# Optimization experiments

Measured on AMD Instinct MI355X. Metric: run time of the kernel, lower is better.

The kernel has to match this reference:

```python
import math
import jax, jax.numpy as jnp
from jax import lax

D_MODEL = 1024
BATCH = 8
SEQ = 4096
DEPTH = 4

N_A_LAYERS = DEPTH // 2
N_B_LAYERS = DEPTH - N_A_LAYERS
D_FF = 4 * D_MODEL
NORM_EPS = 1e-6
NEG = -1e30

DIFF_HEAD_DIM = 64
DIFF_HEADS = D_MODEL // (2 * DIFF_HEAD_DIM)
Q_BLOCK = 128

REL_BUCKETS = 32
REL_MAX_DIST = 128
REL_HEADS = 2 * DIFF_HEADS

NSA_HEAD_DIM = 64
NSA_HEADS = D_MODEL // NSA_HEAD_DIM
NSA_KV_HEADS = 4
NSA_GROUP = NSA_HEADS // NSA_KV_HEADS
CMP_LEN = 32
CMP_STRIDE = 16
CMP_HIDDEN = 256
SLC_LEN = 64
SLC_TOPK = 16
SLC_FORCED_LOCAL = 2
FORCE_BONUS = 1e4
WINDOW = 512
NSA_Q_BLOCK = 32
NSA_IN_COLS = NSA_HEADS * NSA_HEAD_DIM + 3 * NSA_HEADS
KV_COLS = 6 * NSA_KV_HEADS * NSA_HEAD_DIM


def rms_norm(x, g):
    xf = x.astype(jnp.float32)
    y = xf * lax.rsqrt(jnp.mean(xf * xf, axis=-1, keepdims=True) + NORM_EPS)
    return (y * g.astype(jnp.float32)).astype(x.dtype)


def modulate(h, shift, scale):
    return h * (1 + scale) + shift


def t5_bucket(dist):
    n = jnp.maximum(dist, 0)
    max_exact = REL_BUCKETS // 2
    nf = jnp.maximum(n, 1).astype(jnp.float32)
    large = max_exact + (jnp.log(nf / max_exact) / math.log(REL_MAX_DIST / max_exact)
                         * (REL_BUCKETS - max_exact)).astype(jnp.int32)
    large = jnp.minimum(large, REL_BUCKETS - 1)
    return jnp.where(n < max_exact, n, large)


def squared_relu_mlp(h, w1, w2):
    return jnp.square(jax.nn.relu(h @ w1)) @ w2


def diff_attention(h, w_in, w_out, lam, subln, rel_bias, layer_idx):
    B, T, _ = h.shape
    H, d = DIFF_HEADS, DIFF_HEAD_DIM
    q, k, v = jnp.split(h @ w_in, 3, axis=-1)
    q = q.reshape(B, T, H, 2, d)
    k = k.reshape(B, T, H, 2, d)
    v = v.reshape(B, T, H, 2 * d)
    lam_init = 0.8 - 0.6 * math.exp(-0.3 * layer_idx)
    lf = lam.astype(jnp.float32)
    lam_full = jnp.exp(jnp.sum(lf[0] * lf[1])) - jnp.exp(jnp.sum(lf[2] * lf[3])) + lam_init
    bias_tab = rel_bias.reshape(REL_BUCKETS, H, 2).astype(jnp.float32)
    k_pos = jnp.arange(T)
    scale = d ** -0.5
    nblk = T // Q_BLOCK
    qb = q.reshape(B, nblk, Q_BLOCK, H, 2, d).transpose(1, 0, 2, 3, 4, 5)

    def block(args):
        qi, blk = args
        q_pos = blk * Q_BLOCK + jnp.arange(Q_BLOCK)
        dist = q_pos[:, None] - k_pos[None, :]
        bias = bias_tab[t5_bucket(dist)].transpose(2, 3, 0, 1)
        s = jnp.einsum('bqhmd,bkhmd->bhmqk', qi, k,
                       preferred_element_type=jnp.float32) * scale + bias[None]
        s = jnp.where((dist >= 0)[None, None, None], s, NEG)
        p = jax.nn.softmax(s, axis=-1)
        a = p[:, :, 0] - lam_full * p[:, :, 1]
        return jnp.einsum('bhqk,bkhe->bqhe', a.astype(v.dtype), v)

    o = lax.map(block, (qb, jnp.arange(nblk)))
    o = o.transpose(1, 0, 2, 3, 4).reshape(B, T, H, 2 * d)
    o = rms_norm(o, subln) * (1 - lam_init)
    return o.reshape(B, T, H * 2 * d) @ w_out


def nsa_shared_kv(h, w_kv, cmp_pos, cmp_w1, cmp_w2):
    B, T, _ = h.shape
    G, d = NSA_KV_HEADS, NSA_HEAD_DIM
    kv = (h @ w_kv).reshape(B, T, 6, G, d).transpose(2, 0, 3, 1, 4)
    n_cmp = (T - CMP_LEN) // CMP_STRIDE + 1
    idx = jnp.arange(n_cmp)[:, None] * CMP_STRIDE + jnp.arange(CMP_LEN)[None, :]
    blocks = kv[0:2][:, :, :, idx] + cmp_pos[:, None, None, None]
    flat = blocks.reshape(2, B, G, n_cmp, CMP_LEN * d)
    hid = jax.nn.gelu(jnp.einsum('sbgnf,sfh->sbgnh', flat, cmp_w1))
    cmp = jnp.einsum('sbgnh,shd->sbgnd', hid, cmp_w2)
    return (cmp[0], cmp[1], kv[2], kv[3], kv[4], kv[5])


def nsa_attention(h, w_in, w_out, rel_bias, k_cmp, v_cmp, k_slc, v_slc, k_win, v_win):
    B, T, _ = h.shape
    H, G, R, d = NSA_HEADS, NSA_KV_HEADS, NSA_GROUP, NSA_HEAD_DIM
    proj = h @ w_in
    q = proj[..., :H * d].reshape(B, T, G, R, d)
    gates = jax.nn.sigmoid(proj[..., H * d:].astype(jnp.float32)).reshape(B, T, G, R, 3)
    scale = d ** -0.5
    bias_tab = rel_bias.reshape(REL_BUCKETS, G, R).astype(jnp.float32)
    bias_tab_g = bias_tab.transpose(1, 0, 2)
    n_cmp = k_cmp.shape[2]
    n_slc = T // SLC_LEN
    top_k = min(SLC_TOPK, n_slc)
    cmp_start = jnp.arange(n_cmp) * CMP_STRIDE
    cmp_end = cmp_start + CMP_LEN - 1
    slc_start = jnp.arange(n_slc) * SLC_LEN
    overlap = ((cmp_start[:, None] < slc_start[None, :] + SLC_LEN)
               & (cmp_end[:, None] >= slc_start[None, :])).astype(jnp.float32)
    k_slc_blk = k_slc.reshape(B, G, n_slc, SLC_LEN, d)
    v_slc_blk = v_slc.reshape(B, G, n_slc, SLC_LEN, d)
    k_win_pad = jnp.pad(k_win, ((0, 0), (0, 0), (WINDOW, 0), (0, 0)))
    v_win_pad = jnp.pad(v_win, ((0, 0), (0, 0), (WINDOW, 0), (0, 0)))
    b_idx = jnp.arange(B)[:, None, None, None]
    g_idx = jnp.arange(G)[None, :, None, None]
    j_idx = jnp.arange(n_slc)
    in_offs = jnp.arange(SLC_LEN)
    nblk = T // NSA_Q_BLOCK
    qb = q.reshape(B, nblk, NSA_Q_BLOCK, G, R, d).transpose(1, 0, 2, 3, 4, 5)
    gb = gates.reshape(B, nblk, NSA_Q_BLOCK, G, R, 3).transpose(1, 0, 2, 3, 4, 5)

    def block(args):
        qi, gi, blk = args
        q_pos = blk * NSA_Q_BLOCK + jnp.arange(NSA_Q_BLOCK)
        s_c = jnp.einsum('bqgrd,bgnd->bgrqn', qi, k_cmp,
                         preferred_element_type=jnp.float32) * scale
        valid_c = cmp_end[None, :] <= q_pos[:, None]
        p_c = jax.nn.softmax(jnp.where(valid_c, s_c, NEG), axis=-1) * valid_c
        o_c = jnp.einsum('bgrqn,bgnd->bqgrd', p_c.astype(v_cmp.dtype), v_cmp)
        imp = jnp.einsum('bgrqn,nj->bgqj', p_c, overlap)
        q_blk = q_pos // SLC_LEN
        forced = (j_idx[None, :] == 0) | ((j_idx[None, :] <= q_blk[:, None])
                                          & (j_idx[None, :] > q_blk[:, None] - SLC_FORCED_LOCAL))
        imp = jnp.where(forced[None, None], FORCE_BONUS, imp)
        imp = jnp.where((j_idx[None, :] <= q_blk[:, None])[None, None], imp, NEG)
        _, sel = lax.top_k(imp, top_k)
        ks = k_slc_blk[b_idx, g_idx, sel].reshape(B, G, NSA_Q_BLOCK, top_k * SLC_LEN, d)
        vs = v_slc_blk[b_idx, g_idx, sel].reshape(B, G, NSA_Q_BLOCK, top_k * SLC_LEN, d)
        pos_s = (sel[..., None] * SLC_LEN + in_offs).reshape(B, G, NSA_Q_BLOCK, top_k * SLC_LEN)
        dist_s = q_pos[None, None, :, None] - pos_s
        bias_s = bias_tab_g[g_idx, t5_bucket(dist_s)].transpose(0, 1, 4, 2, 3)
        s_s = jnp.einsum('bqgrd,bgqkd->bgrqk', qi, ks,
                         preferred_element_type=jnp.float32) * scale + bias_s
        s_s = jnp.where((dist_s >= 0)[:, :, None], s_s, NEG)
        p_s = jax.nn.softmax(s_s, axis=-1)
        o_s = jnp.einsum('bgrqk,bgqkd->bqgrd', p_s.astype(vs.dtype), vs)
        start = blk * NSA_Q_BLOCK
        kw = lax.dynamic_slice_in_dim(k_win_pad, start, WINDOW + NSA_Q_BLOCK, axis=2)
        vw = lax.dynamic_slice_in_dim(v_win_pad, start, WINDOW + NSA_Q_BLOCK, axis=2)
        k_pos = start - WINDOW + jnp.arange(WINDOW + NSA_Q_BLOCK)
        dist_w = q_pos[:, None] - k_pos[None, :]
        valid_w = (dist_w >= 0) & (dist_w < WINDOW) & (k_pos[None, :] >= 0)
        bias_w = bias_tab[t5_bucket(dist_w)].transpose(2, 3, 0, 1)
        s_w = jnp.einsum('bqgrd,bgkd->bgrqk', qi, kw,
                         preferred_element_type=jnp.float32) * scale + bias_w[None]
        p_w = jax.nn.softmax(jnp.where(valid_w[None, None, None], s_w, NEG), axis=-1)
        o_w = jnp.einsum('bgrqk,bgkd->bqgrd', p_w.astype(vw.dtype), vw)
        o = gi[..., 0:1] * o_c + gi[..., 1:2] * o_s + gi[..., 2:3] * o_w
        return o.astype(qi.dtype)

    o = lax.map(block, (qb, gb, jnp.arange(nblk)))
    o = o.transpose(1, 0, 2, 3, 4, 5).reshape(B, T, H * d)
    return o @ w_out


def setup_inputs(seed: int = 0) -> dict:
    key = jax.random.key(seed)
    ks = jax.random.split(key, 24)
    f32 = jnp.float32
    D, d_a, d_n = D_MODEL, DIFF_HEAD_DIM, NSA_HEAD_DIM
    nrm = lambda k, shape, s: jax.random.normal(k, shape, f32) * s
    gain = lambda k, shape: 1.0 + 0.02 * jax.random.normal(k, shape, f32)
    return {
        "x": nrm(ks[0], (BATCH, SEQ, D), 1.0),
        "c": nrm(ks[1], (BATCH, D), 1.0),
        "rel_bias": nrm(ks[2], (REL_BUCKETS, REL_HEADS), 0.5),
        "ada_w": nrm(ks[3], (DEPTH, D, 6 * D), D ** -0.5),
        "ada_b": nrm(ks[4], (DEPTH, 6 * D), 0.02),
        "attn_norm": gain(ks[5], (DEPTH, D)),
        "mlp_norm": gain(ks[6], (DEPTH, D)),
        "mlp_w1": nrm(ks[7], (DEPTH, D, D_FF), D ** -0.5),
        "mlp_w2": nrm(ks[8], (DEPTH, D_FF, D), D_FF ** -0.5),
        "a_w_in": nrm(ks[9], (N_A_LAYERS, D, 3 * D), D ** -0.5),
        "a_w_out": nrm(ks[10], (N_A_LAYERS, D, D), D ** -0.5),
        "a_lambda": nrm(ks[11], (N_A_LAYERS, 4, d_a), 0.1),
        "a_subln": gain(ks[12], (N_A_LAYERS, 2 * d_a)),
        "kv_ada_w": nrm(ks[13], (D, 2 * D), D ** -0.5),
        "kv_ada_b": nrm(ks[14], (2 * D,), 0.02),
        "kv_norm": gain(ks[15], (D,)),
        "w_kv": nrm(ks[16], (D, KV_COLS), D ** -0.5),
        "cmp_pos": nrm(ks[17], (2, CMP_LEN, d_n), 0.1),
        "cmp_w1": nrm(ks[18], (2, CMP_LEN * d_n, CMP_HIDDEN), (CMP_LEN * d_n) ** -0.5),
        "cmp_w2": nrm(ks[19], (2, CMP_HIDDEN, d_n), CMP_HIDDEN ** -0.5),
        "b_w_in": nrm(ks[20], (N_B_LAYERS, D, NSA_IN_COLS), D ** -0.5),
        "b_w_out": nrm(ks[21], (N_B_LAYERS, D, D), D ** -0.5),
        "final_norm": gain(ks[22], (D,)),
    }


def reference(x, c, rel_bias, ada_w, ada_b, attn_norm, mlp_norm, mlp_w1, mlp_w2,
              a_w_in, a_w_out, a_lambda, a_subln, kv_ada_w, kv_ada_b, kv_norm, w_kv,
              cmp_pos, cmp_w1, cmp_w2, b_w_in, b_w_out, final_norm):
    c_act = jax.nn.silu(c)
    shared = None
    for layer in range(DEPTH):
        mod = (c_act @ ada_w[layer] + ada_b[layer])[:, None, :]
        sh_a, sc_a, gt_a, sh_m, sc_m, gt_m = jnp.split(mod, 6, axis=-1)
        h = modulate(rms_norm(x, attn_norm[layer]), sh_a, sc_a)
        if layer < N_A_LAYERS:
            mix = diff_attention(h, a_w_in[layer], a_w_out[layer], a_lambda[layer],
                                 a_subln[layer], rel_bias, layer)
        else:
            i = layer - N_A_LAYERS
            mix = nsa_attention(h, b_w_in[i], b_w_out[i], rel_bias, *shared)
        x = x + gt_a * mix
        h = modulate(rms_norm(x, mlp_norm[layer]), sh_m, sc_m)
        x = x + gt_m * squared_relu_mlp(h, mlp_w1[layer], mlp_w2[layer])
        if layer == N_A_LAYERS - 1:
            kv_mod = (c_act @ kv_ada_w + kv_ada_b)[:, None, :]
            sh_kv, sc_kv = jnp.split(kv_mod, 2, axis=-1)
            h_kv = modulate(rms_norm(x, kv_norm), sh_kv, sc_kv)
            shared = nsa_shared_kv(h_kv, w_kv, cmp_pos, cmp_w1, cmp_w2)
    return rms_norm(x, final_norm)
```

## Files before the change

kernel.hip:

```cpp
#include <hip/hip_runtime.h>
#include <hip/hip_cooperative_groups.h>
#include <cstdio>
#include <cstdint>
namespace cg = cooperative_groups;

#ifndef NDUP
#define NDUP 0
#endif
#ifndef USE_XCD_BAR
#define USE_XCD_BAR 1
#endif

#define LAS __attribute__((address_space(3)))
typedef unsigned short bf16_t;
typedef short bf16x8 __attribute__((ext_vector_type(8)));
typedef short s16x4 __attribute__((ext_vector_type(4)));
typedef float f32x4 __attribute__((ext_vector_type(4)));
typedef float f32x16 __attribute__((ext_vector_type(16)));
typedef unsigned u32x4 __attribute__((ext_vector_type(4)));
typedef unsigned u32x2 __attribute__((ext_vector_type(2)));
typedef float f32x2_t __attribute__((ext_vector_type(2)));
typedef __bf16 bf16x2_t __attribute__((ext_vector_type(2)));

__device__ __forceinline__ unsigned cvtpk(float lo, float hi) { f32x2_t v = {lo, hi}; bf16x2_t b = __builtin_convertvector(v, bf16x2_t); return __builtin_bit_cast(unsigned, b); }
__device__ __forceinline__ float bf2f(bf16_t v) { return __builtin_bit_cast(float, (unsigned)v << 16); }

constexpr int BATCH = 8, T = 4096, D = 1024, M = BATCH * T, FF = 4096;
constexpr int NQKV = 3072, NKV = 1536, NBIN = 1072, NBINP = 1280;
constexpr float NORM_EPS = 1e-6f;
constexpr float LOG2E = 1.4426950408889634f;
constexpr float SC2 = 0.125f * LOG2E;

constexpr size_t MiB = 1u << 20;
constexpr size_t WS_MOD = 0;
constexpr size_t WS_KVMOD = 4 * 8 * 6144 * 4;
constexpr size_t WS_BAR = 1 * MiB;
constexpr size_t WS_WQKV = 2 * MiB;
constexpr size_t WS_WAO = 14 * MiB;
constexpr size_t WS_W1 = 18 * MiB;
constexpr size_t WS_W2 = 50 * MiB;
constexpr size_t WS_WKV = 82 * MiB;
constexpr size_t WS_WBIN = 85 * MiB;
constexpr size_t WS_WBO = 90 * MiB;
constexpr size_t WS_WC1 = 94 * MiB;
constexpr size_t WS_XN = 96 * MiB;
constexpr size_t WS_BIG = 160 * MiB;
constexpr size_t WS_HID = 224 * MiB;
constexpr size_t WS_KV = 352 * MiB;
constexpr size_t WS_CMP = 448 * MiB;
constexpr size_t WS_O1 = 450 * MiB;
constexpr size_t WS_END = 482 * MiB;

namespace pg8 {
#define PG8_LAS __attribute__((address_space(3)))
constexpr int BM = 256, BK = 64, HALF = 128, HTB = HALF * BK * 2, STAGE_BYTES = 8 * HTB, NXCD = 8, WGM = 8;
__host__ __device__ __forceinline__ int lds_byte(int r, int c) { const int st = (r >> 4) * 2 + (c >> 5), rr = r & 15, cc = c & 31, ob = rr * 64 + cc * 2; return st * 1024 + (ob ^ (((ob >> 9) & 1) << 5)); }
__host__ __device__ __forceinline__ void stage_rc(int b, int& R, int& C) { const int st = b / 1024, sb = b % 1024, swz = sb ^ (((sb >> 9) & 1) << 5); R = (st >> 1) * 16 + swz / 64; C = (st & 1) * 32 + (swz % 64) / 2; }
__host__ __device__ __forceinline__ int perm32(int rho) { const int n = rho >> 4, i = rho & 15; return 8 * (i >> 2) + 4 * n + (i & 3); }

struct Unit { int pm, pn; };
struct Gemm { const bf16_t* A; const bf16_t* Bt; int M, N, K; };

struct Sched {
    int nM, nN, nwg, G, c, mode;
    __device__ void init(int M_, int N_, int G_, int c_, int mode_) { nM = M_ / BM; nN = N_ / BM; nwg = mode_ ? nM : nM * nN; G = G_; c = c_; mode = mode_; }
    __device__ bool next(int i, Unit& u) const {
        const long L = (long)i * G + c; if (L >= nwg) return false;
        if (mode == 1) { u.pm = (int)L; u.pn = (int)L >> 5; return true; }
        int wgid = (int)L; { const int q = nwg / NXCD, r = nwg % NXCD, xcd = wgid % NXCD, off = wgid / NXCD; wgid = (xcd < r ? xcd * (q + 1) : r * (q + 1) + (xcd - r) * q) + off; }
        const int nig = WGM * nN, gid = wgid / nig, fm = gid * WGM, gsz = (nM - fm) < WGM ? (nM - fm) : WGM;
        u.pm = fm + ((wgid % nig) % gsz); u.pn = (wgid % nig) / gsz; return true;
    }
    __device__ __forceinline__ void a_ready(const Unit&) const {}
    __device__ __forceinline__ void done(const Unit&) const {}
};

__device__ __forceinline__ float act_fn(float v, int act) {
    if (act == 1) { const float r = fmaxf(v, 0.f); return r * r; }
    if (act == 2) { const float u = 0.7978845608028654f * (v + 0.044715f * v * v * v); return v * __builtin_amdgcn_rcpf(1.f + __expf(-2.f * u)); }
    return v;
}
struct EpiStore {
    static constexpr bool PERM = true, AFTER_DRAIN = false;
    bf16_t* O; int ldc; int act; int fold; int qcols; int mode;
    __device__ __forceinline__ void operator()(const f32x4 (&acc)[2][2][4][2], const Unit& u, int wr, int wc, int fr, int fq) const {
        const int row0 = u.pm * BM + wr * 64 + fr; const int colt = fold ? 0 : u.pn * BM; const int cw = wc * 32 + 8 * fq;
        const float qs = (u.pn * BM < qcols) ? 0.18033688011112042f : 1.0f;
        const int b = (u.pm * BM) / T, t0 = (u.pm * BM) % T + wr * 64 + fr;
        size_t base[2]; size_t rstride;
        if (mode == 1 && colt >= 1024) {
            if (colt < 2048) { rstride = 64;
#pragma unroll
                for (int bj = 0; bj < 2; ++bj) { const int hd = (colt - 1024) / 128 + bj; base[bj] = (size_t)M * 1024 + ((size_t)((b * 8 + hd) * 2 + (cw >> 6)) * T + t0) * 64 + (cw & 63); } }
            else { rstride = 128;
#pragma unroll
                for (int bj = 0; bj < 2; ++bj) { const int hd = (colt - 2048) / 128 + bj; base[bj] = (size_t)2 * M * 1024 + ((size_t)(b * 8 + hd) * T + t0) * 128 + cw; } }
        } else if (mode == 2) { rstride = 64;
#pragma unroll
            for (int bj = 0; bj < 2; ++bj) { const int c2 = bj * 128 + cw; base[bj] = ((size_t)((u.pn * 8 + b) * 4 + (c2 >> 6)) * T + t0) * 64 + (c2 & 63); }
        } else { rstride = (size_t)ldc;
#pragma unroll
            for (int bj = 0; bj < 2; ++bj) base[bj] = (size_t)row0 * ldc + colt + cw + bj * HALF;
        }
#pragma unroll
        for (int ai = 0; ai < 2; ++ai)
#pragma unroll
            for (int m = 0; m < 4; ++m) { const size_t ro = (size_t)(ai * HALF + m * 16) * rstride;
#pragma unroll
                for (int bj = 0; bj < 2; ++bj) { f32x4 v0 = acc[ai][bj][m][0], v1 = acc[ai][bj][m][1];
                    if (act) {
#pragma unroll
                        for (int e = 0; e < 4; ++e) { v0[e] = act_fn(v0[e], act); v1[e] = act_fn(v1[e], act); } }
                    v0 = v0 * qs; v1 = v1 * qs;
                    u32x4 w; w.x = cvtpk(v0[0], v0[1]); w.y = cvtpk(v0[2], v0[3]); w.z = cvtpk(v1[0], v1[1]); w.w = cvtpk(v1[2], v1[3]);
                    *(u32x4*)(O + base[bj] + ro) = w; } }
    }
};
struct EpiResid {
    static constexpr bool PERM = false, AFTER_DRAIN = false;
    const float* base; float* out; const float* gate; int row_off;
    __device__ __forceinline__ void operator()(const f32x4 (&acc)[2][2][4][2], const Unit& u, int wr, int wc, int fr, int fq) const {
        const int rt = row_off + u.pm * BM; const int b = rt / T; const int row0 = rt + wr * 64 + fr; const int col0 = u.pn * BM + wc * 32 + 4 * fq;
        f32x4 gv[2][2];
#pragma unroll
        for (int bj = 0; bj < 2; ++bj)
#pragma unroll
            for (int n = 0; n < 2; ++n) gv[bj][n] = *(const f32x4*)(gate + (size_t)b * 6144 + col0 + bj * HALF + n * 16);
#pragma unroll
        for (int aim = 0; aim < 4; ++aim) { const int ai = aim >> 1, m0 = (aim & 1) * 2;
            f32x4 xin[2][2][2];
#pragma unroll
            for (int mm = 0; mm < 2; ++mm) { const size_t off = (size_t)(row0 + ai * HALF + (m0 + mm) * 16) * D + col0;
#pragma unroll
                for (int bj = 0; bj < 2; ++bj)
#pragma unroll
                    for (int n = 0; n < 2; ++n) xin[mm][bj][n] = *(const f32x4*)(base + off + bj * HALF + n * 16); }
            asm volatile("" ::: "memory");
#pragma unroll
            for (int mm = 0; mm < 2; ++mm) { const int m = m0 + mm; const size_t off = (size_t)(row0 + ai * HALF + m * 16) * D + col0;
#pragma unroll
                for (int bj = 0; bj < 2; ++bj)
#pragma unroll
                    for (int n = 0; n < 2; ++n) *(f32x4*)(out + off + bj * HALF + n * 16) = xin[mm][bj][n] + gv[bj][n] * acc[ai][bj][m][n]; }
            asm volatile("" ::: "memory");
        }
    }
};

template <class Epi, class SchedT, bool ALIGN_EPI = false, bool SP2 = false>
__device__ __forceinline__ void gemm_phase(PG8_LAS unsigned char* lds, const Gemm g, const SchedT& S, const Epi& E) {
    int tid_ = threadIdx.x; asm volatile("" : "+v"(tid_));
    const int tid = tid_, wid = __builtin_amdgcn_readfirstlane(tid >> 6), lane = tid & 63, wr = wid >> 2, wc = wid & 3, fr = lane & 15, fq = lane >> 4;
    const int K = g.K, nt = K / BK;
    unsigned voffA[2], voffB[2];
#pragma unroll
    for (int i = 0; i < 2; ++i) { int R, C; stage_rc(tid * 16 + i * 8192, R, C); const int Rb = Epi::PERM ? ((R & ~31) + perm32(R & 31)) : R;
        voffA[i] = (unsigned)(R * K + C) * 2u; voffB[i] = (unsigned)(Rb * K + C) * 2u; }
    const size_t kstep = (size_t)(BK * 2);
    const size_t hstep = (size_t)HALF * K * 2;
    const size_t tstep = 2 * hstep;
    const unsigned ldsw = (unsigned)wid * 1024u;
    const int aoff = lds_byte(wr * 64 + fr, fq * 8), boff = lds_byte(wc * 32 + fr, fq * 8);
#define PG8_SA(b, h) (((b) * 2 + (h)) * HTB)
#define PG8_SB(b, h) ((4 + (b) * 2 + (h)) * HTB)
#define PG8_STAGE(bufoff, gbase, voff) do { _Pragma("unroll") for (int _i = 0; _i < 2; ++_i) \
        __builtin_amdgcn_global_load_lds((const unsigned*)((const char*)(gbase) + (voff)[_i]), (PG8_LAS unsigned*)(lds + (bufoff) + ldsw + _i * 8192), 16, 0, 0); } while (0)
#define PG8_LDA(dst, b, h) do { _Pragma("unroll") for (int m = 0; m < 4; ++m) _Pragma("unroll") for (int k = 0; k < 2; ++k) dst[m][k] = *(const PG8_LAS bf16x8*)(lds + PG8_SA(b, h) + aoff + m * 2048 + k * 1024); } while (0)
#define PG8_LDB(dst, b, h) do { _Pragma("unroll") for (int n = 0; n < 2; ++n) _Pragma("unroll") for (int k = 0; k < 2; ++k) dst[n][k] = *(const PG8_LAS bf16x8*)(lds + PG8_SB(b, h) + boff + n * 2048 + k * 1024); } while (0)
#define PG8_MMA(ai, bj, At, Bt) do { __builtin_amdgcn_s_setprio(1); _Pragma("unroll") for (int m = 0; m < 4; ++m) _Pragma("unroll") for (int n = 0; n < 2; ++n) _Pragma("unroll") for (int k = 0; k < 2; ++k) \
        acc[ai][bj][m][n] = __builtin_amdgcn_mfma_f32_16x16x32_bf16(Bt[n][k], At[m][k], acc[ai][bj][m][n], 0, 0, 0); __builtin_amdgcn_s_setprio(0); } while (0)
#define PG8_WAIT_V(n) asm volatile("s_waitcnt vmcnt(" #n ")" ::: "memory")
#define PG8_WAIT_L(n) asm volatile("s_waitcnt lgkmcnt(" #n ")" ::: "memory")
#define PG8_BAR __builtin_amdgcn_s_barrier()
#define PG8_SCHED __builtin_amdgcn_sched_barrier(0)
    Unit cur, nxt; int ui = 0;
    if (!S.next(0, cur)) return;
    f32x4 acc[2][2][4][2];
#pragma unroll
    for (int a = 0; a < 2; ++a)
#pragma unroll
        for (int b = 0; b < 2; ++b)
#pragma unroll
// ... 432 lines not shown
#pragma unroll
          for (int e = 0; e < 3; ++e) gate[e] = __builtin_amdgcn_rcpf(1.f + __expf(-bf2f(pp[1024 + hq * 3 + e]))); }
        f32x16 ot[2]; ot[0] = f32x16{}; ot[1] = f32x16{};
        const int nmaxb = (t0 + 32) >> 4; const int nct = min(4, (nmaxb >> 6) + 1);
        const unsigned long long umc = (1ull << nct) - 1ull;
        const bf16_t* Kc = CMP + (size_t)((0 * 8 + b) * 4 + g) * 256 * 64;
        const bf16_t* Vc = CMP + (size_t)((1 * 8 + b) * 4 + g) * 256 * 64;
        const int nlim = min((qpos - 31) >> 4, 254);
        float mc = -1e30f, lc = 0.f;
        { int tid = tid0_; asm volatile("" : "+v"(tid)); const int lane = tid & 63, r32 = lane & 31, hh = lane >> 5; (void)r32; (void)hh;
        TILE_LOOP_BEGIN(1, umc, Kc, Vc, pc_, pc_)
            f32x16 sa, sb; qk_tile(sa, sb, qf, st + ATT_K0, lane);
            score_elem<false>(sa, sb, nlim - kt * 64 - hh * 4, 1 << 30, bt);
            const float mx = row_max32(sa, sb); const float mn = fmaxf(mc, mx);
            lc *= __builtin_amdgcn_exp2f(mc - mn); mc = mn;
            float sum = 0.f;
#pragma unroll
            for (int i = 0; i < 16; ++i) sum += __builtin_amdgcn_exp2f(sa[i] - mc) + __builtin_amdgcn_exp2f(sb[i] - mc);
            lc += sum;
        TILE_LOOP_END(1) }
        {
            const float lt = pair_sum(lc); const float invl = lt > 0.f ? __builtin_amdgcn_rcpf(lt) : 0.f;
            f32x16 oc[2]; oc[0] = f32x16{}; oc[1] = f32x16{};
            int tid = tid0_; asm volatile("" : "+v"(tid)); const int lane = tid & 63, r32 = lane & 31, hh = lane >> 5; (void)r32; (void)hh;
            LAS float* impr = IMP + (r * 64 + qh * 32 + r32) * 65;
            TILE_LOOP_BEGIN(1, umc, Kc, Vc, pc_, pc_)
                f32x16 sa, sb; qk_tile(sa, sb, qf, st + ATT_K0, lane);
                score_elem<false>(sa, sb, nlim - kt * 64 - hh * 4, 1 << 30, bt);
#pragma unroll
                for (int i = 0; i < 16; ++i) { sa[i] = __builtin_amdgcn_exp2f(sa[i] - mc) * invl; sb[i] = __builtin_amdgcn_exp2f(sb[i] - mc) * invl; }
#pragma unroll
                for (int kb = 0; kb < 2; ++kb)
#pragma unroll
                    for (int ig = 0; ig < 4; ++ig) { const int j = kt * 16 + kb * 8 + ig * 2 + hh;
                        const float g4 = kb ? ((sb[ig * 4] + sb[ig * 4 + 1]) + (sb[ig * 4 + 2] + sb[ig * 4 + 3])) : ((sa[ig * 4] + sa[ig * 4 + 1]) + (sa[ig * 4 + 2] + sa[ig * 4 + 3]));
                        impr[j] += g4; }
                asm volatile("s_waitcnt lgkmcnt(0)" ::: "memory");
#pragma unroll
                for (int kb = 0; kb < 2; ++kb)
#pragma unroll
                    for (int ig = 0; ig < 4; ++ig) { const int j = kt * 16 + kb * 8 + ig * 2 + hh;
                        impr[j + 1] += kb ? sb[ig * 4 + 3] : sa[ig * 4 + 3]; }
                asm volatile("s_waitcnt lgkmcnt(0)" ::: "memory");
                bf16x8 P[4];
                { u32x4 w0 = {cvtpk(sa[0], sa[1]), cvtpk(sa[2], sa[3]), cvtpk(sa[4], sa[5]), cvtpk(sa[6], sa[7])};
                  u32x4 w1 = {cvtpk(sa[8], sa[9]), cvtpk(sa[10], sa[11]), cvtpk(sa[12], sa[13]), cvtpk(sa[14], sa[15])};
                  u32x4 w2 = {cvtpk(sb[0], sb[1]), cvtpk(sb[2], sb[3]), cvtpk(sb[4], sb[5]), cvtpk(sb[6], sb[7])};
                  u32x4 w3 = {cvtpk(sb[8], sb[9]), cvtpk(sb[10], sb[11]), cvtpk(sb[12], sb[13]), cvtpk(sb[14], sb[15])};
                  P[0] = __builtin_bit_cast(bf16x8, w0); P[1] = __builtin_bit_cast(bf16x8, w1); P[2] = __builtin_bit_cast(bf16x8, w2); P[3] = __builtin_bit_cast(bf16x8, w3); }
                pv_tile<2, VP64>(oc, P, st + ATT_V0, lane);
            TILE_LOOP_END(1)
            ot[0] = oc[0] * gate[0]; ot[1] = oc[1] * gate[0];
        }
        {
            unsigned long long wun = 0ull;
            int tid = tid0_; asm volatile("" : "+v"(tid)); const int lane = tid & 63, r32 = lane & 31, hh = lane >> 5; (void)r32; (void)hh;
            if (qblk < 16) {
                const unsigned long long mk = (2ull << qblk) - 1ull;
                if (lane < 8) SEL[wid * 8 + lane] = mk;
                wun = mk;
            } else
#pragma unroll 1
            for (int k = 0; k < 8; ++k) {
                const int q = wid * 8 + k;
                float v = ((IMP[(0 * 64 + q) * 65 + lane] + IMP[(1 * 64 + q) * 65 + lane]) + IMP[(2 * 64 + q) * 65 + lane]) + IMP[(3 * 64 + q) * 65 + lane];
                if (lane == 0 || lane == qblk || lane == qblk - 1) v = 1e4f;
                if (lane > qblk) v = -1e30f;
                int rank = 0; const int vi = __builtin_bit_cast(int, v);
#pragma unroll 8
                for (int jj = 0; jj < 64; ++jj) { const float vj = __builtin_bit_cast(float, __builtin_amdgcn_readlane(vi, jj)); rank += (vj > v || (vj == v && jj < lane)) ? 1 : 0; }
                const unsigned long long mk = __builtin_amdgcn_ballot_w64(rank < 16 && lane <= qblk);
                if (lane == 0) SEL[q] = mk;
                wun |= mk;
            }
            if (lane == 0) { atomicOr((unsigned*)&UM[0], (unsigned)wun); atomicOr((unsigned*)&UM[1], (unsigned)(wun >> 32)); }
            __syncthreads();
        }
        {
            int tid = tid0_; asm volatile("" : "+v"(tid)); const int lane = tid & 63, r32 = lane & 31, hh = lane >> 5; (void)r32; (void)hh;
            const unsigned long long ums = (unsigned long long)UM[0] | ((unsigned long long)UM[1] << 32);
            const unsigned long long mysel = SEL[qh * 32 + r32];
            f32x16 o[2]; o[0] = f32x16{}; o[1] = f32x16{};
            float m = -1e30f, l = 0.f;
            const bf16_t* Kg = KVB + (size_t)((2 * 8 + b) * 4 + g) * T * 64;
            const bf16_t* Vg = KVB + (size_t)((3 * 8 + b) * 4 + g) * T * 64;
            bf16x8 P[4];
            PP_BEGIN(1, 2, ums, Kg, Vg, pkv_, pkv_)
                const bool sel = (mysel >> kt) & 1ull;
                const int k0 = kt * 64;
                f32x16 sa, sb; qk_tile_sw<true>(sa, sb, qf, nullptr, st, lane);
                if (qw - (k0 + 63) < 113) score_elem<true>(sa, sb, qpos - k0 - hh * 4, 1 << 30, bt);
                softmax_step<2>(sa, sb, m, l, o, P, sel);
            PP_MID(1, 2, Kg, Vg, pkv_, pkv_)
                pv_tile_sw<2, 128>(o, P, st + 8192, lane);
            PP_END(2)
            const float lt = pair_sum(l); const float sc = gate[1] * __builtin_amdgcn_rcpf(lt);
            ot[0] += o[0] * sc; ot[1] += o[1] * sc;
        }
        {
            int tid = tid0_; asm volatile("" : "+v"(tid)); const int lane = tid & 63, r32 = lane & 31, hh = lane >> 5; (void)r32; (void)hh;
            const int lo = max(0, qblk - 8);
            const unsigned long long hiM = qblk >= 63 ? ~0ull : ((1ull << (qblk + 1)) - 1ull);
            const unsigned long long umw = hiM & ~((1ull << lo) - 1ull);
            f32x16 o[2]; o[0] = f32x16{}; o[1] = f32x16{};
            float m = -1e30f, l = 0.f;
            const bf16_t* Kg = KVB + (size_t)((4 * 8 + b) * 4 + g) * T * 64;
            const bf16_t* Vg = KVB + (size_t)((5 * 8 + b) * 4 + g) * T * 64;
            bf16x8 P[4];
            PP_BEGIN(1, 2, umw, Kg, Vg, pkv_, pkv_)
                const int k0 = kt * 64;
                f32x16 sa, sb; qk_tile_sw<true>(sa, sb, qf, nullptr, st, lane);
                if (qw - (k0 + 63) < 113 || qw + 31 - k0 >= 512) score_elem<true>(sa, sb, qpos - k0 - hh * 4, 512, bt);
                softmax_step<2>(sa, sb, m, l, o, P, true);
            PP_MID(1, 2, Kg, Vg, pkv_, pkv_)
                pv_tile_sw<2, 128>(o, P, st + 8192, lane);
            PP_END(2)
            const float lt = pair_sum(l); const float sc = gate[2] * __builtin_amdgcn_rcpf(lt);
            ot[0] += o[0] * sc; ot[1] += o[1] * sc;
        }
        { int tid = tid0_; asm volatile("" : "+v"(tid)); const int lane = tid & 63, r32 = lane & 31, hh = lane >> 5; (void)r32; (void)hh;
          bf16_t* op = O + (rowbase + qpos) * D + hq * 64 + hh * 4;
#pragma unroll
          for (int cc = 0; cc < 2; ++cc)
#pragma unroll
              for (int g4 = 0; g4 < 4; ++g4) { u32x2 w; w.x = cvtpk(ot[cc][g4 * 4], ot[cc][g4 * 4 + 1]); w.y = cvtpk(ot[cc][g4 * 4 + 2], ot[cc][g4 * 4 + 3]);
                  *(u32x2*)(op + cc * 32 + g4 * 8) = w; } }
    }
    __builtin_amdgcn_s_setprio(0);
}

#define XB_TMO      128
#define XB_XCNT(j)  (256  + 64 * (j))
#define XB_XSUB(j)  (1280 + 64 * (j))
#define XB_XGEN(j)  (2304 + 64 * (j))
#define XB_TOP      3328
#define XB_TOPGEN   3392
#define XCD_BAR_WORDS 3456
#define XB_SPIN_CAP (1u << 18)

__device__ __forceinline__ unsigned xb_ld(unsigned* p)              { return __hip_atomic_load(p, __ATOMIC_RELAXED, __HIP_MEMORY_SCOPE_AGENT); }
__device__ __forceinline__ unsigned xb_add(unsigned* p, unsigned v) { return __hip_atomic_fetch_add(p, v, __ATOMIC_RELAXED, __HIP_MEMORY_SCOPE_AGENT); }
__device__ __forceinline__ unsigned xb_xcc_id() { return (unsigned)__builtin_amdgcn_s_getreg((3 << 11) | 20) & 0xFu; }
#define XB_SPIN(cond, bar) do { unsigned _sp = 0; while (cond) { __builtin_amdgcn_s_sleep(1); \
    if ((++_sp & 255u) == 0u) { if (xb_ld(&(bar)[XB_TMO])) break; if (_sp > XB_SPIN_CAP) { atomicAdd(&(bar)[XB_TMO], 1u); break; } } } } while (0)

struct XcdBarrier {
    unsigned* bar; unsigned x;
    volatile LAS unsigned* st;
};

__device__ __forceinline__ XcdBarrier xcd_barrier_post(unsigned* bar, volatile LAS unsigned* st) {
    XcdBarrier b; b.bar = bar; b.x = xb_xcc_id(); b.st = st;
    if (threadIdx.x == 0) (void)xb_add(&bar[XB_XCNT(b.x)], 1u);
    return b;
}
__device__ __forceinline__ void xcd_barrier_complete(unsigned* bar, unsigned x, unsigned& nloc, unsigned& nx) {
    const unsigned G = gridDim.x * gridDim.y * gridDim.z;
    unsigned sum, cnt, mine, sp = 0u;
    for (;;) {
        sum = 0u; cnt = 0u; mine = 0u;
#pragma unroll
        for (unsigned j = 0; j < 16; ++j) { const unsigned c = xb_ld(&bar[XB_XCNT(j)]); sum += c; cnt += (c > 0u) ? 1u : 0u; mine = (j == x) ? c : mine; }
        if (sum == G) break;
        __builtin_amdgcn_s_sleep(1);
        if ((++sp & 255u) == 0u) { if (xb_ld(&bar[XB_TMO])) break; if (sp > XB_SPIN_CAP) { atomicAdd(&bar[XB_TMO], 1u); break; } }
    }
    nloc = mine > 0u ? mine : 1u; nx = cnt > 0u ? cnt : 1u;
}

__device__ __forceinline__ void xcd_barrier(const XcdBarrier& b) {
    asm volatile("s_waitcnt vmcnt(0)" ::: "memory");
    __syncthreads();
    if (threadIdx.x == 0) {
        unsigned* bar = b.bar;
        __builtin_amdgcn_s_waitcnt(0);
        unsigned nloc = b.st[0], nx = b.st[1];
        if (nloc == 0u) { xcd_barrier_complete(bar, b.x, nloc, nx); b.st[0] = nloc; b.st[1] = nx; }
        const unsigned old = xb_add(&bar[XB_XSUB(b.x)], 1u);
        const unsigned gen = old / nloc;
        if (old + 1u == (gen + 1u) * nloc) {
            __builtin_amdgcn_fence(__ATOMIC_RELEASE, "agent");
            asm volatile("s_waitcnt vmcnt(0)" ::: "memory");
            const unsigned og = xb_add(&bar[XB_TOP], 1u);
            const unsigned tg = og / nx;
            if (og + 1u == (tg + 1u) * nx) xb_add(&bar[XB_TOPGEN], 1u);
            else XB_SPIN(xb_ld(&bar[XB_TOPGEN]) == tg, bar);
            __builtin_amdgcn_fence(__ATOMIC_ACQUIRE, "agent");
            xb_add(&bar[XB_XGEN(b.x)], 1u);
            asm volatile("s_waitcnt vmcnt(0)" ::: "memory");
        } else {
            XB_SPIN(xb_ld(&bar[XB_XGEN(b.x)]) == gen, bar);
            __builtin_amdgcn_fence(__ATOMIC_ACQUIRE, "agent");
            asm volatile("s_waitcnt vmcnt(0)" ::: "memory");
        }
    }
    __syncthreads();
}

__global__ void __launch_bounds__(512, 2) mk_fwd(Params p) {
    extern __shared__ __attribute__((aligned(16))) unsigned char lds_raw[];
    LAS unsigned char* lds = (LAS unsigned char*)lds_raw;
    volatile LAS unsigned* bar_st = (volatile LAS unsigned*)(lds + LDS_BARST);
    if (threadIdx.x < 2) bar_st[threadIdx.x] = 0u;
    __syncthreads();
    (void)xcd_barrier_post((unsigned*)(p.ws + WS_BAR), bar_st);
    typedef const char __attribute__((address_space(4)))* kaptr_t;
    for (int step = p.step_lo; step < p.step_hi; ++step) {
        kaptr_t ka = (kaptr_t)__builtin_amdgcn_kernarg_segment_ptr();
        asm volatile("" : "+s"(ka));
        int tid_ = threadIdx.x; asm volatile("" : "+v"(tid_));
        int c_ = blockIdx.x; asm volatile("" : "+s"(c_));
        int G_ = gridDim.x; asm volatile("" : "+s"(G_));
        const int tid = tid_, lane = tid & 63, wave = __builtin_amdgcn_readfirstlane(tid >> 6);
        const int G = G_, c = c_;
        const int gw = c * 8 + wave, NGW = G * 8;
#define PIN(i) (*(const float* const __attribute__((address_space(4)))*)(ka + 8 * (i)))
        unsigned char* ws = *(unsigned char* const __attribute__((address_space(4)))*)(ka + 8 * 24);
        const float* x_in = PIN(0);
        float* xres = *(float* const __attribute__((address_space(4)))*)(ka + 8 * 23);
        float* mod = (float*)(ws + WS_MOD);
        float* kvmod = (float*)(ws + WS_KVMOD);
        bf16_t* XN = (bf16_t*)(ws + WS_XN);
        bf16_t* BIG = (bf16_t*)(ws + WS_BIG);
        bf16_t* HID = (bf16_t*)(ws + WS_HID);
        bf16_t* KVB = (bf16_t*)(ws + WS_KV);
        bf16_t* CMP = (bf16_t*)(ws + WS_CMP);
        int kind, layer = 0, sub = 0;
        int es = step;
#ifdef DUP_CLASS
        {
            int s = 0, e = 0;
            for (e = 0; e < 43; ++e) {
                int k2, l2 = 0, s2 = 0;
                if (e == 0) k2 = 0; else if (e <= 18) { k2 = 1; l2 = (e - 1) / 9; s2 = (e - 1) % 9; } else if (e <= 23) { k2 = 2; s2 = e - 19; } else if (e <= 41) { k2 = 1; l2 = 2 + (e - 24) / 9; s2 = (e - 24) % 9; } else k2 = 3;
                const bool d = (DUP_CLASS == 1 && k2 == 1 && s2 == 2 && l2 < 2) || (DUP_CLASS == 2 && k2 == 1 && s2 == 2 && l2 >= 2) ||
                               (DUP_CLASS == 3 && k2 == 1 && (s2 == 5 || s2 == 7)) || (DUP_CLASS == 4 && ((k2 == 1 && (s2 == 0 || s2 == 4)) || (k2 == 2 && s2 == 0))) ||
                               (DUP_CLASS == 5 && k2 == 1 && s2 == 1) || (DUP_CLASS == 6 && k2 == 0) || (DUP_CLASS == 7 && k2 == 2);
                if (s == step) break; ++s; if (d) { if (s == step) break; ++s; }
            }
            es = e;
        }
#endif
        if (es == 0) kind = 0;
        else if (es <= 18) { kind = 1; layer = (es - 1) / 9; sub = (es - 1) % 9; }
        else if (es <= 23) { kind = 2; sub = es - 19; }
        else if (es <= 41) { kind = 1; layer = 2 + (es - 24) / 9; sub = (es - 24) % 9; }
        else kind = 3;

        int gwn = gw, ngwn = NGW;
        if (G > 128) {
            if (kind == 1 && layer == 2 && sub == 0) continue;
            if (kind == 2 && sub == 3 && c >= 64) { kind = 1; layer = 2; sub = 0; gwn = (c - 64) * 8 + wave; ngwn = (G - 64) * 8; }
        }
        if (kind == 0) {
            {
                LAS float* scr = (LAS float*)(lds + wave * 16384);
                for (int it = gw;; it += NGW) {
                    int rr = it; const float* src; bf16_t* dst; int K, Ns;
                    if (rr < 2 * 1536) { const int l = rr / 1536; rr %= 1536; src = PIN(9) + (size_t)l * D * NQKV; dst = (bf16_t*)(ws + WS_WQKV) + (size_t)l * NQKV * D; K = D; Ns = NQKV; }
                    else if ((rr -= 3072) < 2 * 512) { const int l = rr / 512; rr %= 512; src = PIN(10) + (size_t)l * D * D; dst = (bf16_t*)(ws + WS_WAO) + (size_t)l * D * D; K = D; Ns = D; }
                    else if ((rr -= 1024) < 4 * 2048) { const int l = rr / 2048; rr %= 2048; src = PIN(7) + (size_t)l * D * FF; dst = (bf16_t*)(ws + WS_W1) + (size_t)l * D * FF; K = D; Ns = FF; }
                    else if ((rr -= 8192) < 4 * 2048) { const int l = rr / 2048; rr %= 2048; src = PIN(8) + (size_t)l * D * FF; dst = (bf16_t*)(ws + WS_W2) + (size_t)l * D * FF; K = FF; Ns = D; }
                    else if ((rr -= 8192) < 768) { src = PIN(16); dst = (bf16_t*)(ws + WS_WKV); K = D; Ns = NKV; }
                    else if ((rr -= 768) < 2 * 544) { const int l = rr / 544; rr %= 544; src = PIN(20) + (size_t)l * D * NBIN; dst = (bf16_t*)(ws + WS_WBIN) + (size_t)l * NBINP * D; K = D; Ns = NBIN; }
                    else if ((rr -= 1088) < 2 * 512) { const int l = rr / 512; rr %= 512; src = PIN(21) + (size_t)l * D * D; dst = (bf16_t*)(ws + WS_WBO) + (size_t)l * D * D; K = D; Ns = D; }
                    else if ((rr -= 1024) < 2 * 256) { const int l = rr / 256; rr %= 256; src = PIN(18) + (size_t)l * 2048 * 256; dst = (bf16_t*)(ws + WS_WC1) + (size_t)l * 256 * 2048; K = 2048; Ns = 256; }
                    else break;
                    transpose_item(src, K, Ns, dst, scr, rr, lane);
                }
                { unsigned z_ = 0u; asm volatile("" : "+v"(z_));
                for (int i = c * 512 + tid; i < 2 * 192 * 1024 / 8; i += G * 512) { const int l = i / (192 * 128), rem = i % (192 * 128);
                    *(u32x4*)((bf16_t*)(ws + WS_WBIN) + (size_t)l * NBINP * D + (size_t)1088 * D + (size_t)rem * 8) = (u32x4){z_, z_, z_, z_}; } }
            }
            __syncthreads();
            {
                LAS float* cact = (LAS float*)lds;
                LAS float* red = (LAS float*)(lds + 32768);
                for (int i = tid; i < 8192; i += 512) { const float v = PIN(1)[i]; cact[i] = v * __builtin_amdgcn_rcpf(1.f + __expf(-v)); }
                __syncthreads();
                for (int cgi = c; cgi < 416; cgi += G) {
                    const float* W; const float* bias; float* outp; int N, col0, ostride;
                    if (cgi < 384) { const int l = cgi / 96; col0 = (cgi % 96) * 64; W = PIN(3) + (size_t)l * D * 6144; N = 6144; bias = PIN(4) + l * 6144; outp = mod + (size_t)l * 8 * 6144; ostride = 6144; }
                    else { col0 = (cgi - 384) * 64; W = PIN(13); N = 2048; bias = PIN(14); outp = kvmod; ostride = 2048; }
                    float acc[8];
#pragma unroll
                    for (int b = 0; b < 8; ++b) acc[b] = 0.f;
                    const float* wp = W + (size_t)(wave * 128) * N + col0 + lane;
#pragma unroll 32
                    for (int k = 0; k < 128; ++k) { const float wv = wp[(size_t)k * N];
#pragma unroll
                        for (int b = 0; b < 8; ++b) acc[b] += cact[b * 1024 + wave * 128 + k] * wv; }
#pragma unroll
                    for (int b = 0; b < 8; ++b) red[(wave * 8 + b) * 64 + lane] = acc[b];
                    __syncthreads();
                    { const int b = tid >> 6; float s = 0.f;
#pragma unroll
                      for (int w = 0; w < 8; ++w) s += red[(w * 8 + b) * 64 + lane];
                      outp[(size_t)b * ostride + col0 + lane] = s + bias[col0 + lane]; }
                    __syncthreads();
                }
            }
        } else if (kind == 3 || (kind == 1 && (sub == 0 || sub == 4)) || (kind == 2 && sub == 0)) {
            const float* src = (kind == 1 && layer == 0 && sub == 0) ? x_in : xres;
            const float* gamma; const float* shift = nullptr; const float* scale = nullptr; int bstride = 0;
            if (kind == 3) gamma = PIN(22);
            else if (kind == 2) { gamma = PIN(15); shift = kvmod; scale = kvmod + 1024; bstride = 2048; }
            else if (sub == 0) { gamma = PIN(5) + layer * D; shift = mod + (size_t)layer * 8 * 6144; scale = shift + 1024; bstride = 6144; }
            else { gamma = PIN(6) + layer * D; shift = mod + (size_t)layer * 8 * 6144 + 3072; scale = shift + 1024; bstride = 6144; }
            int tid = tid_; asm volatile("" : "+v"(tid)); const int lane = tid & 63; (void)lane;
            for (int chunk = gwn; chunk < M / 16; chunk += ngwn) {
                const int row0 = chunk * 16, b = row0 / T;
                f32x4 A[4], Bv[4];
#pragma unroll
                for (int j = 0; j < 4; ++j) { const int col = 4 * lane + 256 * j; const f32x4 gm = *(const f32x4*)(gamma + col);
                    if (scale) { const f32x4 sc = *(const f32x4*)(scale + (size_t)b * bstride + col); A[j] = gm * (sc + 1.0f); Bv[j] = *(const f32x4*)(shift + (size_t)b * bstride + col); }
                    else { A[j] = gm; Bv[j] = (f32x4){0.f, 0.f, 0.f, 0.f}; } }
#pragma unroll 1
                for (int rq = 0; rq < 16; rq += 4) {
                    f32x4 v[4][4];
#pragma unroll
                    for (int r4 = 0; r4 < 4; ++r4)
#pragma unroll
                        for (int j = 0; j < 4; ++j) v[r4][j] = *(const f32x4*)(src + (size_t)(row0 + rq + r4) * D + 4 * lane + 256 * j);
#pragma unroll
                    for (int r4 = 0; r4 < 4; ++r4) {
                        const size_t ro = (size_t)(row0 + rq + r4) * D; float ss = 0.f;
#pragma unroll
                        for (int j = 0; j < 4; ++j) ss += (v[r4][j].x * v[r4][j].x + v[r4][j].y * v[r4][j].y) + (v[r4][j].z * v[r4][j].z + v[r4][j].w * v[r4][j].w);
                        const float rstd = rsqrtf(wave_sum(ss, lane) * (1.f / D) + NORM_EPS);
#pragma unroll
                        for (int j = 0; j < 4; ++j) { const f32x4 y = v[r4][j] * rstd * A[j] + Bv[j];
                            if (kind == 3) *(f32x4*)(xres + ro + 4 * lane + 256 * j) = y;
                            else { u32x2 w; w.x = cvtpk(y.x, y.y); w.y = cvtpk(y.z, y.w); *(u32x2*)(XN + ro + 4 * lane + 256 * j) = w; } }
                    }
                }
            }
        } else if (kind == 1 && sub == 2) {
#ifndef NO_DIFF
            if (layer < 2) diff_attn_phase((LAS char*)lds, BIG, XN, PIN(2), PIN(11) + layer * 256, PIN(12) + layer * 128, layer, (float*)(ws + WS_O1) + (size_t)c * 32768, G, c);
#endif
#ifndef NO_NSA
            if (layer >= 2) nsa_phase((LAS char*)lds, BIG, KVB, CMP, XN, PIN(2), G, c);
#endif
        } else if (kind == 2 && sub == 2) {
            int tid = tid_; asm volatile("" : "+v"(tid)); const int lane = tid & 63; (void)lane;
            for (size_t idx = (size_t)c * 512 + tid; idx < (size_t)16384 * 256; idx += (size_t)G * 512) {
                const int row = (int)(idx >> 8), c8 = (int)(idx & 255), l = c8 >> 3, d0 = (c8 & 7) * 8;
                const int n = row & 255, g = (row >> 8) & 3, b = (row >> 10) & 7, s = row >> 13;
                const int t = 16 * n + l;
                unsigned z_ = 0u; asm volatile("" : "+v"(z_));
                u32x4 o = {z_, z_, z_, z_};
                if (t < T) {
                    const u32x4 kv = *(const u32x4*)(KVB + ((size_t)((s * 8 + b) * 4 + g) * T + t) * 64 + d0);
                    const float* pp = PIN(17) + (s * 32 + l) * 64 + d0;
                    const f32x4 p0 = *(const f32x4*)pp, p1 = *(const f32x4*)(pp + 4);
                    o.x = cvtpk(bf2f((bf16_t)(kv.x & 0xffff)) + p0.x, bf2f((bf16_t)(kv.x >> 16)) + p0.y);
                    o.y = cvtpk(bf2f((bf16_t)(kv.y & 0xffff)) + p0.z, bf2f((bf16_t)(kv.y >> 16)) + p0.w);
                    o.z = cvtpk(bf2f((bf16_t)(kv.z & 0xffff)) + p1.x, bf2f((bf16_t)(kv.z >> 16)) + p1.y);
                    o.w = cvtpk(bf2f((bf16_t)(kv.w & 0xffff)) + p1.z, bf2f((bf16_t)(kv.w >> 16)) + p1.w);
                }
                *(u32x4*)(BIG + (size_t)row * 2048 + c8 * 8) = o;
            }
        } else if (kind == 2 && sub == 4) {
            int tid = tid_; asm volatile("" : "+v"(tid)); const int lane = tid & 63; (void)lane;
            for (int rg = gw; rg < 16384 / 8; rg += NGW) {
                const int row0 = rg * 8, s = row0 >> 13;
                const float* w2 = PIN(19) + (size_t)s * 256 * 64 + lane;
                float acc[8];
#pragma unroll
                for (int i = 0; i < 8; ++i) acc[i] = 0.f;
                for (int h = 0; h < 256; h += 2) {
                    const float wa = w2[(size_t)h * 64], wb = w2[(size_t)(h + 1) * 64];
#pragma unroll
                    for (int i = 0; i < 8; ++i) { const unsigned hv = *(const unsigned*)(HID + (size_t)(row0 + i) * 256 + h);
                        acc[i] += bf2f((bf16_t)(hv & 0xffff)) * wa + bf2f((bf16_t)(hv >> 16)) * wb; }
                }
#pragma unroll
                for (int i = 0; i < 8; ++i) CMP[(size_t)(row0 + i) * 64 + lane] = (bf16_t)f2bf(acc[i]);
            }
        } else {
            pg8::Gemm g; pg8::Sched S;
            bool resid = false; pg8::EpiStore ES{nullptr, 0, 0, 0, 0, 0}; pg8::EpiResid ER{nullptr, nullptr, nullptr, 0};
            if (kind == 2 && sub == 1) { g = pg8::Gemm{XN, (const bf16_t*)(ws + WS_WKV), M, NKV, D}; S.init(M, NKV, G, c, 0); ES = pg8::EpiStore{KVB, NKV, 0, 0, 0, 2}; }
            else if (kind == 2) { g = pg8::Gemm{BIG, (const bf16_t*)(ws + WS_WC1), 16384, 512, 2048}; S.init(16384, 512, G, c, 1); ES = pg8::EpiStore{HID, 256, 2, 1, 0, 0}; }
            else if (sub == 1) {
                if (layer < 2) { g = pg8::Gemm{XN, (const bf16_t*)(ws + WS_WQKV) + (size_t)layer * NQKV * D, M, NQKV, D}; S.init(M, NQKV, G, c, 0); ES = pg8::EpiStore{BIG, 1024, 0, 0, 1024, 1}; }
                else { g = pg8::Gemm{XN, (const bf16_t*)(ws + WS_WBIN) + (size_t)(layer - 2) * NBINP * D, M, NBINP, D}; S.init(M, NBINP, G, c, 0); ES = pg8::EpiStore{BIG, NBINP, 0, 0, 1024, 0}; }
            } else if (sub == 3) {
                const bf16_t* W = layer < 2 ? (const bf16_t*)(ws + WS_WAO) + (size_t)layer * D * D : (const bf16_t*)(ws + WS_WBO) + (size_t)(layer - 2) * D * D;
                g = pg8::Gemm{XN, W, M, D, D}; S.init(M, D, G, c, 0); resid = true;
                ER = pg8::EpiResid{layer == 0 ? x_in : xres, xres, mod + (size_t)layer * 8 * 6144 + 2048, 0};
            } else if (sub == 5 || sub == 7) {
                const int half = (sub - 5) / 2;
                g = pg8::Gemm{XN + (size_t)half * 16384 * D, (const bf16_t*)(ws + WS_W1) + (size_t)layer * D * FF, 16384, FF, D}; S.init(16384, FF, G, c, 0); ES = pg8::EpiStore{BIG, FF, 1, 0, 0, 0};
            } else {
                const int half = (sub - 6) / 2;
                g = pg8::Gemm{BIG, (const bf16_t*)(ws + WS_W2) + (size_t)layer * D * FF, 16384, D, FF}; S.init(16384, D, G, c, 0); resid = true;
                ER = pg8::EpiResid{xres, xres, mod + (size_t)layer * 8 * 6144 + 5120, half * 16384};
            }
#ifndef NO_GEMM
            if (resid) pg8::gemm_phase<pg8::EpiResid, pg8::Sched, true, true>(lds, g, S, ER);
            else pg8::gemm_phase<pg8::EpiStore, pg8::Sched, true, true>(lds, g, S, ES);
#endif
        }
        if (step + 1 < p.step_hi) {
#if USE_XCD_BAR
            if (p.step_hi < 0) cg::this_grid().sync();
            else { XcdBarrier xb; xb.bar = (unsigned*)(ws + WS_BAR); xb.x = xb_xcc_id(); xb.st = (volatile LAS unsigned*)(lds + LDS_BARST); xcd_barrier(xb); }
#else
            cg::this_grid().sync();
#endif
        }
    }
}

extern "C" void kernel_launch(void* const* d_in, const int* in_sizes, int n_in, void* d_out, int out_size, void* d_ws, size_t ws_size, hipStream_t stream) {
    static int grid = 0;
    if (grid == 0) {
        if (n_in != 23 || out_size != M * D || ws_size < WS_END) { fprintf(stderr, "kernel_launch: unexpected shapes (n_in %d out %d ws %zu)\n", n_in, out_size, ws_size); grid = -1; return; }
        int dev = 0, cus = 0, per_cu = 0;
        hipGetDevice(&dev);
        hipDeviceGetAttribute(&cus, hipDeviceAttributeMultiprocessorCount, dev);
        hipFuncSetAttribute((const void*)mk_fwd, hipFuncAttributeMaxDynamicSharedMemorySize, LDS_BYTES);
        if (hipOccupancyMaxActiveBlocksPerMultiprocessor(&per_cu, (const void*)mk_fwd, 512, LDS_BYTES) != hipSuccess || per_cu < 1) { fprintf(stderr, "kernel_launch: occupancy query says %d\n", per_cu); per_cu = 1; }
        (void)hipGetLastError();
        grid = cus;
    }
    if (grid < 0) return;
    hipMemsetAsync((char*)d_ws + WS_BAR, 0, 16384, stream);
    Params p{};
    for (int i = 0; i < 23; ++i) p.in[i] = (const float*)d_in[i];
    p.out = (float*)d_out; p.ws = (unsigned char*)d_ws; p.step_lo = 0; p.step_hi = 43 + NDUP;
    void* args[] = {&p};
    hipError_t e = hipLaunchCooperativeKernel((const void*)mk_fwd, dim3(grid), dim3(512), args, LDS_BYTES, stream);
    if (e != hipSuccess) fprintf(stderr, "cooperative launch failed: %s (grid %d)\n", hipGetErrorString(e), grid);
}
```

Measured before the change: 6.986 ms.

## Fuse MLP second-half steps and relocate shared KV buffers to drop a grid barrier

Moves the compressed-KV slices 0/1 of the shared K/V projection into a separate workspace region and reindexes the selection/window attention reads. This frees workspace so the second MLP up-projection can write to its own half of the hidden buffer rather than overwriting the first. Step 7 is now skipped and its GEMM runs back-to-back with step 6 inside one step, removing one grid-wide barrier per layer. The trade-off is more workspace aliasing (KV01 and CMP overlapping other regions), which risks conflicts if the lifetimes overlap.

```diff
diff --git a/kernel.hip b/kernel.hip
--- a/kernel.hip
+++ b/kernel.hip
@@ -46,10 +46,11 @@
 constexpr size_t WS_XN = 96 * MiB;
 constexpr size_t WS_BIG = 160 * MiB;
 constexpr size_t WS_HID = 224 * MiB;
-constexpr size_t WS_KV = 352 * MiB;
-constexpr size_t WS_CMP = 448 * MiB;
-constexpr size_t WS_O1 = 450 * MiB;
-constexpr size_t WS_END = 482 * MiB;
+constexpr size_t WS_KV = 416 * MiB;
+constexpr size_t WS_CMP = 94 * MiB;
+constexpr size_t WS_O1 = 416 * MiB;
+constexpr size_t WS_KV01 = 288 * MiB;
+constexpr size_t WS_END = 480 * MiB;
 
 namespace pg8 {
 #define PG8_LAS __attribute__((address_space(3)))
@@ -82,7 +83,7 @@
 }
 struct EpiStore {
     static constexpr bool PERM = true, AFTER_DRAIN = false;
-    bf16_t* O; int ldc; int act; int fold; int qcols; int mode;
+    bf16_t* O; int ldc; int act; int fold; int qcols; int mode; long alt;
     __device__ __forceinline__ void operator()(const f32x4 (&acc)[2][2][4][2], const Unit& u, int wr, int wc, int fr, int fq) const {
         const int row0 = u.pm * BM + wr * 64 + fr; const int colt = fold ? 0 : u.pn * BM; const int cw = wc * 32 + 8 * fq;
         const float qs = (u.pn * BM < qcols) ? 0.18033688011112042f : 1.0f;
@@ -97,7 +98,8 @@
                 for (int bj = 0; bj < 2; ++bj) { const int hd = (colt - 2048) / 128 + bj; base[bj] = (size_t)2 * M * 1024 + ((size_t)(b * 8 + hd) * T + t0) * 128 + cw; } }
         } else if (mode == 2) { rstride = 64;
 #pragma unroll
-            for (int bj = 0; bj < 2; ++bj) { const int c2 = bj * 128 + cw; base[bj] = ((size_t)((u.pn * 8 + b) * 4 + (c2 >> 6)) * T + t0) * 64 + (c2 & 63); }
+            for (int bj = 0; bj < 2; ++bj) { const int c2 = bj * 128 + cw; const int s4 = u.pn < 2 ? u.pn : u.pn - 2;
+                base[bj] = (size_t)((long)(((size_t)((s4 * 8 + b) * 4 + (c2 >> 6)) * T + t0) * 64 + (c2 & 63)) + (u.pn < 2 ? alt : 0l)); }
         } else { rstride = (size_t)ldc;
 #pragma unroll
             for (int bj = 0; bj < 2; ++bj) base[bj] = (size_t)row0 * ldc + colt + cw + bj * HALF;
@@ -696,8 +698,8 @@
             const unsigned long long mysel = SEL[qh * 32 + r32];
             f32x16 o[2]; o[0] = f32x16{}; o[1] = f32x16{};
             float m = -1e30f, l = 0.f;
-            const bf16_t* Kg = KVB + (size_t)((2 * 8 + b) * 4 + g) * T * 64;
-            const bf16_t* Vg = KVB + (size_t)((3 * 8 + b) * 4 + g) * T * 64;
+            const bf16_t* Kg = KVB + (size_t)((0 * 8 + b) * 4 + g) * T * 64;
+            const bf16_t* Vg = KVB + (size_t)((1 * 8 + b) * 4 + g) * T * 64;
             bf16x8 P[4];
             PP_BEGIN(1, 2, ums, Kg, Vg, pkv_, pkv_)
                 const bool sel = (mysel >> kt) & 1ull;
@@ -718,8 +720,8 @@
             const unsigned long long umw = hiM & ~((1ull << lo) - 1ull);
             f32x16 o[2]; o[0] = f32x16{}; o[1] = f32x16{};
             float m = -1e30f, l = 0.f;
-            const bf16_t* Kg = KVB + (size_t)((4 * 8 + b) * 4 + g) * T * 64;
-            const bf16_t* Vg = KVB + (size_t)((5 * 8 + b) * 4 + g) * T * 64;
+            const bf16_t* Kg = KVB + (size_t)((2 * 8 + b) * 4 + g) * T * 64;
+            const bf16_t* Vg = KVB + (size_t)((3 * 8 + b) * 4 + g) * T * 64;
             bf16x8 P[4];
             PP_BEGIN(1, 2, umw, Kg, Vg, pkv_, pkv_)
                 const int k0 = kt * 64;
@@ -866,6 +868,7 @@
             if (kind == 1 && layer == 2 && sub == 0) continue;
             if (kind == 2 && sub == 3 && c >= 64) { kind = 1; layer = 2; sub = 0; gwn = (c - 64) * 8 + wave; ngwn = (G - 64) * 8; }
         }
+        if (kind == 1 && sub == 7) continue;
         if (kind == 0) {
             {
                 LAS float* scr = (LAS float*)(lds + wave * 16384);
@@ -965,7 +968,7 @@
                 unsigned z_ = 0u; asm volatile("" : "+v"(z_));
                 u32x4 o = {z_, z_, z_, z_};
                 if (t < T) {
-                    const u32x4 kv = *(const u32x4*)(KVB + ((size_t)((s * 8 + b) * 4 + g) * T + t) * 64 + d0);
+                    const u32x4 kv = *(const u32x4*)((const bf16_t*)(ws + WS_KV01) + ((size_t)((s * 8 + b) * 4 + g) * T + t) * 64 + d0);
                     const float* pp = PIN(17) + (s * 32 + l) * 64 + d0;
                     const f32x4 p0 = *(const f32x4*)pp, p1 = *(const f32x4*)(pp + 4);
                     o.x = cvtpk(bf2f((bf16_t)(kv.x & 0xffff)) + p0.x, bf2f((bf16_t)(kv.x >> 16)) + p0.y);
@@ -993,29 +996,33 @@
                 for (int i = 0; i < 8; ++i) CMP[(size_t)(row0 + i) * 64 + lane] = (bf16_t)f2bf(acc[i]);
             }
         } else {
+            for (int rep = 0; rep < 2; ++rep) {
+            int esub = sub;
+            if (rep == 1) { if (kind == 1 && sub == 6) esub = 7; else break; }
             pg8::Gemm g; pg8::Sched S;
-            bool resid = false; pg8::EpiStore ES{nullptr, 0, 0, 0, 0, 0}; pg8::EpiResid ER{nullptr, nullptr, nullptr, 0};
-            if (kind == 2 && sub == 1) { g = pg8::Gemm{XN, (const bf16_t*)(ws + WS_WKV), M, NKV, D}; S.init(M, NKV, G, c, 0); ES = pg8::EpiStore{KVB, NKV, 0, 0, 0, 2}; }
-            else if (kind == 2) { g = pg8::Gemm{BIG, (const bf16_t*)(ws + WS_WC1), 16384, 512, 2048}; S.init(16384, 512, G, c, 1); ES = pg8::EpiStore{HID, 256, 2, 1, 0, 0}; }
-            else if (sub == 1) {
-                if (layer < 2) { g = pg8::Gemm{XN, (const bf16_t*)(ws + WS_WQKV) + (size_t)layer * NQKV * D, M, NQKV, D}; S.init(M, NQKV, G, c, 0); ES = pg8::EpiStore{BIG, 1024, 0, 0, 1024, 1}; }
-                else { g = pg8::Gemm{XN, (const bf16_t*)(ws + WS_WBIN) + (size_t)(layer - 2) * NBINP * D, M, NBINP, D}; S.init(M, NBINP, G, c, 0); ES = pg8::EpiStore{BIG, NBINP, 0, 0, 1024, 0}; }
-            } else if (sub == 3) {
+            bool resid = false; pg8::EpiStore ES{nullptr, 0, 0, 0, 0, 0, 0}; pg8::EpiResid ER{nullptr, nullptr, nullptr, 0};
+            if (kind == 2 && sub == 1) { g = pg8::Gemm{XN, (const bf16_t*)(ws + WS_WKV), M, NKV, D}; S.init(M, NKV, G, c, 0); ES = pg8::EpiStore{KVB, NKV, 0, 0, 0, 2, (long)((WS_KV01 / 2)) - (long)(WS_KV / 2)}; }
+            else if (kind == 2) { g = pg8::Gemm{BIG, (const bf16_t*)(ws + WS_WC1), 16384, 512, 2048}; S.init(16384, 512, G, c, 1); ES = pg8::EpiStore{HID, 256, 2, 1, 0, 0, 0}; }
+            else if (esub == 1) {
+                if (layer < 2) { g = pg8::Gemm{XN, (const bf16_t*)(ws + WS_WQKV) + (size_t)layer * NQKV * D, M, NQKV, D}; S.init(M, NQKV, G, c, 0); ES = pg8::EpiStore{BIG, 1024, 0, 0, 1024, 1, 0}; }
+                else { g = pg8::Gemm{XN, (const bf16_t*)(ws + WS_WBIN) + (size_t)(layer - 2) * NBINP * D, M, NBINP, D}; S.init(M, NBINP, G, c, 0); ES = pg8::EpiStore{BIG, NBINP, 0, 0, 1024, 0, 0}; }
+            } else if (esub == 3) {
                 const bf16_t* W = layer < 2 ? (const bf16_t*)(ws + WS_WAO) + (size_t)layer * D * D : (const bf16_t*)(ws + WS_WBO) + (size_t)(layer - 2) * D * D;
                 g = pg8::Gemm{XN, W, M, D, D}; S.init(M, D, G, c, 0); resid = true;
                 ER = pg8::EpiResid{layer == 0 ? x_in : xres, xres, mod + (size_t)layer * 8 * 6144 + 2048, 0};
-            } else if (sub == 5 || sub == 7) {
-                const int half = (sub - 5) / 2;
-                g = pg8::Gemm{XN + (size_t)half * 16384 * D, (const bf16_t*)(ws + WS_W1) + (size_t)layer * D * FF, 16384, FF, D}; S.init(16384, FF, G, c, 0); ES = pg8::EpiStore{BIG, FF, 1, 0, 0, 0};
+            } else if (esub == 5 || esub == 7) {
+                const int half = (esub - 5) / 2;
+                g = pg8::Gemm{XN + (size_t)half * 16384 * D, (const bf16_t*)(ws + WS_W1) + (size_t)layer * D * FF, 16384, FF, D}; S.init(16384, FF, G, c, 0); ES = pg8::EpiStore{BIG + (size_t)half * 16384 * FF, FF, 1, 0, 0, 0, 0};
             } else {
-                const int half = (sub - 6) / 2;
-                g = pg8::Gemm{BIG, (const bf16_t*)(ws + WS_W2) + (size_t)layer * D * FF, 16384, D, FF}; S.init(16384, D, G, c, 0); resid = true;
+                const int half = (esub - 6) / 2;
+                g = pg8::Gemm{BIG + (size_t)half * 16384 * FF, (const bf16_t*)(ws + WS_W2) + (size_t)layer * D * FF, 16384, D, FF}; S.init(16384, D, G, c, 0); resid = true;
                 ER = pg8::EpiResid{xres, xres, mod + (size_t)layer * 8 * 6144 + 5120, half * 16384};
             }
 #ifndef NO_GEMM
             if (resid) pg8::gemm_phase<pg8::EpiResid, pg8::Sched, true, true>(lds, g, S, ER);
             else pg8::gemm_phase<pg8::EpiStore, pg8::Sched, true, true>(lds, g, S, ES);
 #endif
+            }
         }
         if (step + 1 < p.step_hi) {
 #if USE_XCD_BAR
```

Result: no change. 6.962 ms (-0.4%).
